# Performance work log

Hardware: AMD Instinct MI355X
Metric: run time of the kernel (lower is better)

Reference implementation:

```python
"""One inference step of a hybrid diffusion / flow-matching backbone (2 trunk layers).

Trunk (shared by both request groups, same parameter arrays):
  layer i uses token mixer (i mod 2): 0 -> bidirectional HGRN2 gated linear recurrence
  (chunkwise form), 1 -> chunked gMLP spatial-gating token MLP; every layer is followed by
  a squared-ReLU channel MLP.  Every sub-layer is pre-RMSNorm + adaLN (shift, scale, gate
  from SiLU(cond) through a per-layer linear map) with a gated residual add; final RMSNorm.
  Context tokens use cond = c_ctx (learned constant) and only read context tokens; latent
  tokens use cond = c.  The HGRN2 latent scans start from the final context scan state of
  the same direction; the chunk MLP treats context and latent as separate sequences.

Inputs:
  x_prompt   (BATCH, SEQ, D_MODEL)          context tokens of new requests (group i)
  x_sample   (DEC_BATCH, DEC_SEQ, D_MODEL)  noisy latent tokens, flattened GRID_W-wide grid (group ii)
  state_hgrn (DEC_BATCH, N_A, 2, H, DK, DV) cached final context scan states of every HGRN2
                                            layer (axis 2: 0 = forward, 1 = backward direction),
                                            for PAST_LEN context tokens
  c          (DEC_BATCH, D_MODEL)           conditioning vectors of the denoising requests
  c_ctx      (D_MODEL,)                     learned constant conditioning for context tokens
  + weights.
Outputs (tuple):
  y_prompt       (BATCH, SEQ, D_MODEL)
  y_sample       (DEC_BATCH, DEC_SEQ, D_MODEL)
  new_state_hgrn (BATCH, N_A, 2, H, DK, DV)  final context scan states of group (i)
"""
import jax, jax.numpy as jnp
from jax import lax

D_MODEL = 1024
BATCH = 16
SEQ = 256
DEPTH = 2
DEC_BATCH = 4
DEC_SEQ = 4096

GRID_W = 64
N_MIXERS = 2
N_A = (DEPTH + 1) // 2
N_B = DEPTH // 2
HG_HEADS = 8
HG_DK = D_MODEL // HG_HEADS
HG_DV = D_MODEL // HG_HEADS
SCAN_CHUNK = 64
MIX_CHUNK = 128
ROWS_PER_CHUNK = MIX_CHUNK // GRID_W
CM_GROUPS = 8
CM_GROUP_W = D_MODEL // CM_GROUPS
D_FF = 4 * D_MODEL
N_MOD = 6
EPS = 1e-6


def rmsnorm(x, g):
    xf = x.astype(jnp.float32)
    y = xf * lax.rsqrt(jnp.mean(xf * xf, axis=-1, keepdims=True) + EPS)
    return (y * g.astype(jnp.float32)).astype(x.dtype)


def layernorm(x, g, b):
    xf = x.astype(jnp.float32)
    mu = jnp.mean(xf, axis=-1, keepdims=True)
    var = jnp.mean(jnp.square(xf - mu), axis=-1, keepdims=True)
    y = (xf - mu) * lax.rsqrt(var + EPS) * g.astype(jnp.float32) + b.astype(jnp.float32)
    return y.astype(x.dtype)


def adaln(cvec, w, b):
    m = jax.nn.silu(cvec) @ w + b
    return [t[:, None, :] for t in jnp.split(m, N_MOD, axis=-1)]


def gla_scan(q, k, v, g, s0):
    """Chunkwise gated linear recurrence S_t = diag(exp(g_t)) S_{t-1} + k_t v_t^T, o_t = S_t^T q_t.
    q, k, g: (B, L, H, DK); v: (B, L, H, DV); s0: (B, H, DK, DV). Returns o (B, L, H, DV), S_L."""
    Bn, L, H, _ = q.shape
    DV = v.shape[-1]
    n = L // SCAN_CHUNK

    def to_chunks(a):
        return a.reshape(Bn, n, SCAN_CHUNK, a.shape[2], a.shape[3]).transpose(1, 0, 3, 2, 4)

    mask = jnp.tril(jnp.ones((SCAN_CHUNK, SCAN_CHUNK), dtype=bool))[:, :, None]

    def step(S, inp):
        qc, kc, vc, gc = inp
        b = jnp.cumsum(gc, axis=2)
        o = jnp.einsum('bhtk,bhkv->bhtv', qc * jnp.exp(b), S)
        diff = jnp.where(mask, b[:, :, :, None, :] - b[:, :, None, :, :], -jnp.inf)
        att = jnp.einsum('bhtk,bhsk,bhtsk->bhts', qc, kc, jnp.exp(diff))
        o = o + jnp.einsum('bhts,bhsv->bhtv', att, vc)
        b_last = b[:, :, -1:, :]
        S = jnp.exp(b_last[:, :, 0, :])[..., None] * S + jnp.einsum(
            'bhsk,bhsv->bhkv', kc * jnp.exp(b_last - b), vc)
        return S, o

    S, o = lax.scan(step, s0.astype(jnp.float32), (to_chunks(q), to_chunks(k), to_chunks(v), to_chunks(g)))
    o = o.transpose(1, 0, 3, 2, 4).reshape(Bn, L, H, DV)
    return o, S


def hgrn2_mixer(h, s0_fwd, s0_bwd, w_in, lb, onorm_g, w_out):
    """Bidirectional HGRN2. h (B, L, D); lb (2, H*DK) lower bounds per direction."""
    Bn, L, _ = h.shape
    z = h @ w_in
    zq, zff, zfb, zi, zg = jnp.split(z, 5, axis=-1)
    q = jax.nn.silu(zq.astype(jnp.float32)).reshape(Bn, L, HG_HEADS, HG_DK)
    v = zi.astype(jnp.float32).reshape(Bn, L, HG_HEADS, HG_DV)

    def gates(zf, lbd):
        f = lbd + (1.0 - lbd) * jax.nn.sigmoid(zf.astype(jnp.float32))
        return (1.0 - f).reshape(Bn, L, HG_HEADS, HG_DK), jnp.log(f).reshape(Bn, L, HG_HEADS, HG_DK)

    k_f, g_f = gates(zff, lb[0])
    k_b, g_b = gates(zfb, lb[1])
    o_f, s_f = gla_scan(q, k_f, v, g_f, s0_fwd)
    rev = lambda a: jnp.flip(a, axis=1)
    o_b, s_b = gla_scan(rev(q), rev(k_b), rev(v), rev(g_b), s0_bwd)
    o = o_f + rev(o_b)
    o = o * lax.rsqrt(jnp.mean(o * o, axis=-1, keepdims=True) + EPS) * onorm_g.astype(jnp.float32)
    o = o.reshape(Bn, L, D_MODEL) * jax.nn.silu(zg.astype(jnp.float32))
    return o.astype(h.dtype) @ w_out, s_f, s_b


def chunk_mlp_mixer(h, n_chunks, w_in, ln_g, ln_b, w_s, b_s, w_out):
    """gMLP spatial gating within chunks of MIX_CHUNK positions. h (B, L, D), L = n_chunks*MIX_CHUNK."""
    Bn, L, _ = h.shape
    z = jax.nn.gelu(h @ w_in)
    u, v = jnp.split(z, 2, axis=-1)
    v = layernorm(v, ln_g, ln_b).reshape(Bn, n_chunks, MIX_CHUNK, CM_GROUPS, CM_GROUP_W)
    s = jnp.einsum('gpq,bnqgc->bnpgc', w_s, v) + b_s.T[:, :, None]
    return (u * s.reshape(Bn, L, D_MODEL)) @ w_out


def sqrelu_mlp(h, w1, w2):
    return jnp.square(jax.nn.relu(h @ w1)) @ w2


def setup_inputs(seed: int = 0) -> dict:
    key = jax.random.key(seed)
    ks = jax.random.split(key, 24)
    nrm = lambda k, shape, s=1.0: jax.random.normal(k, shape, jnp.float32) * s
    D = D_MODEL
    return {
        "x_prompt": nrm(ks[0], (BATCH, SEQ, D)),
        "x_sample": nrm(ks[1], (DEC_BATCH, DEC_SEQ, D)),
        "state_hgrn": nrm(ks[2], (DEC_BATCH, N_A, 2, HG_HEADS, HG_DK, HG_DV), 0.5),
        "c": nrm(ks[3], (DEC_BATCH, D)),
        "c_ctx": nrm(ks[4], (D,)),
        "ada_w": nrm(ks[5], (DEPTH, D, N_MOD * D), 0.5 * D ** -0.5),
        "ada_b": nrm(ks[6], (DEPTH, N_MOD * D), 0.02),
        "norm_mix_g": 1.0 + nrm(ks[7], (DEPTH, D), 0.02),
        "norm_mlp_g": 1.0 + nrm(ks[8], (DEPTH, D), 0.02),
        "mlp_w1": nrm(ks[9], (DEPTH, D, D_FF), D ** -0.5),
        "mlp_w2": nrm(ks[10], (DEPTH, D_FF, D), D_FF ** -0.5),
        "hgrn_w_in": nrm(ks[11], (N_A, D, 5 * D), D ** -0.5),
        "hgrn_lb_logits": nrm(ks[12], (N_A + 1, 2, HG_HEADS * HG_DK)),
        "hgrn_onorm_g": 1.0 + nrm(ks[13], (N_A, HG_HEADS, HG_DV), 0.02),
        "hgrn_w_out": nrm(ks[14], (N_A, D, D), D ** -0.5),
        "cm_w_in": nrm(ks[15], (N_B, D, 2 * D), D ** -0.5),
        "cm_ln_g": 1.0 + nrm(ks[16], (N_B, D), 0.02),
        "cm_ln_b": nrm(ks[17], (N_B, D), 0.02),
        "cm_w_s": nrm(ks[18], (N_B, CM_GROUPS, MIX_CHUNK, MIX_CHUNK), MIX_CHUNK ** -0.5),
        "cm_b_s": 1.0 + nrm(ks[19], (N_B, CM_GROUPS, MIX_CHUNK), 0.02),
        "cm_w_out": nrm(ks[20], (N_B, D, D), D ** -0.5),
        "final_norm_g": 1.0 + nrm(ks[21], (D,), 0.02),
    }


def reference(x_prompt, x_sample, state_hgrn, c, c_ctx, ada_w, ada_b, norm_mix_g, norm_mlp_g,
              mlp_w1, mlp_w2, hgrn_w_in, hgrn_lb_logits, hgrn_onorm_g, hgrn_w_out,
              cm_w_in, cm_ln_g, cm_ln_b, cm_w_s, cm_b_s, cm_w_out, final_norm_g):
    ctx = x_prompt
    lat = x_sample
    n_ctx_batch, ctx_len, _ = ctx.shape
    rows = lat.shape[1] // GRID_W
    ctx_cond = c_ctx[None, :]
    lb_all = jnp.cumsum(jax.nn.softmax(hgrn_lb_logits.astype(jnp.float32), axis=0), axis=0)
    zero_state = jnp.zeros((n_ctx_batch, HG_HEADS, HG_DK, HG_DV), jnp.float32)
    new_states = []
    for i in range(DEPTH):
        j = i // N_MIXERS
        sh1c, sc1c, gt1c, sh2c, sc2c, gt2c = adaln(ctx_cond, ada_w[i], ada_b[i])
        sh1l, sc1l, gt1l, sh2l, sc2l, gt2l = adaln(c, ada_w[i], ada_b[i])
        h_ctx = rmsnorm(ctx, norm_mix_g[i]) * (1.0 + sc1c) + sh1c
        h_lat = rmsnorm(lat, norm_mix_g[i]) * (1.0 + sc1l) + sh1l
        if i % N_MIXERS == 0:
            o_ctx, s_f, s_b = hgrn2_mixer(h_ctx, zero_state, zero_state, hgrn_w_in[j], lb_all[j],
                                          hgrn_onorm_g[j], hgrn_w_out[j])
            o_lat, _, _ = hgrn2_mixer(h_lat, state_hgrn[:, j, 0], state_hgrn[:, j, 1], hgrn_w_in[j],
                                      lb_all[j], hgrn_onorm_g[j], hgrn_w_out[j])
            new_states.append(jnp.stack([s_f, s_b], axis=1).astype(x_prompt.dtype))
        else:
            o_ctx = chunk_mlp_mixer(h_ctx, ctx_len // MIX_CHUNK, cm_w_in[j], cm_ln_g[j], cm_ln_b[j],
                                    cm_w_s[j], cm_b_s[j], cm_w_out[j])
            o_lat = chunk_mlp_mixer(h_lat, rows // ROWS_PER_CHUNK, cm_w_in[j], cm_ln_g[j], cm_ln_b[j],
                                    cm_w_s[j], cm_b_s[j], cm_w_out[j])
        ctx = ctx + gt1c * o_ctx
        lat = lat + gt1l * o_lat
        h_ctx = rmsnorm(ctx, norm_mlp_g[i]) * (1.0 + sc2c) + sh2c
        h_lat = rmsnorm(lat, norm_mlp_g[i]) * (1.0 + sc2l) + sh2l
        ctx = ctx + gt2c * sqrelu_mlp(h_ctx, mlp_w1[i], mlp_w2[i])
        lat = lat + gt2l * sqrelu_mlp(h_lat, mlp_w1[i], mlp_w2[i])
    y_prompt = rmsnorm(ctx, final_norm_g)
    y_sample = rmsnorm(lat, final_norm_g)
    new_state_hgrn = jnp.stack(new_states, axis=1)
    return (y_prompt, y_sample, new_state_hgrn)
```

## Files before the change

kernel.hip:

```cpp
#include <hip/hip_runtime.h>
#include <cstdio>
#include <cstdint>

#ifndef MK_FAST_GEMM
#define MK_FAST_GEMM 1
#endif
#ifndef MK_SCAN_HYBRID
#define MK_SCAN_HYBRID 0
#endif
#ifndef MK_SCAN_DBG
#define MK_SCAN_DBG 0
#endif
#ifndef MK_FAST_SCAN
#define MK_FAST_SCAN 1
#endif
#ifndef MK_LAUNCH_PER_PHASE
#define MK_LAUNCH_PER_PHASE 0
#endif

#define GAS __attribute__((address_space(1)))
#define LAS __attribute__((address_space(3)))
typedef _Float16 h16;
typedef _Float16 h16x2 __attribute__((ext_vector_type(2)));
typedef _Float16 h16x4 __attribute__((ext_vector_type(4)));
typedef _Float16 h16x8 __attribute__((ext_vector_type(8)));
typedef float f32x2 __attribute__((ext_vector_type(2)));
typedef float f32x4 __attribute__((ext_vector_type(4)));
typedef unsigned u32x2 __attribute__((ext_vector_type(2)));
typedef unsigned u32x4 __attribute__((ext_vector_type(4)));
typedef unsigned short bf16_t;
typedef __bf16 bf16x2_t __attribute__((ext_vector_type(2)));

constexpr int D = 1024, M_CTX = 4096, M_LAT = 16384, M = M_CTX + M_LAT, FF = 4096, NCOND = 5, NH = 8, HD = 128;
constexpr int N_HIN = 5 * D, N_CIN = 2 * D;
constexpr float EPS = 1e-6f;
constexpr int NWAVES = 8, NTHREADS = 512, NPHASES = 14;
constexpr int LDS_BYTES = 147456, MISC_OFF = 131072 + 320;

constexpr size_t MiB = 1u << 20;
constexpr size_t WS_CTL = 0, CTL_ZERO_BYTES = 1 * MiB;
constexpr int CW_TMO = 0, CW_BAR = 1024, CW_MOD = 8192, CW_RSQ_A = CW_MOD + 2 * NCOND * 6 * D, CW_RSQ_B = CW_RSQ_A + M, CW_RSQ_C = CW_RSQ_B + M,
              CW_RSQ_D = CW_RSQ_C + M, CW_VS1 = CW_RSQ_D + M, CW_VS2 = CW_VS1 + M, CW_END = CW_VS2 + M;
static_assert((size_t)CW_END * 4 <= CTL_ZERO_BYTES, "ctl words");
constexpr size_t WS_VEC = 1 * MiB;
constexpr int VW_GN = 0  , VW_BMLP = VW_GN + 3 * NCOND * D  , VW_BCM = VW_BMLP + 2 * NCOND * FF  , VW_LB = VW_BCM + NCOND * N_CIN  , VW_END = VW_LB + 2 * D;
static_assert((size_t)VW_END * 4 <= MiB, "vec words");
constexpr size_t WS_W_HIN = 2 * MiB, WS_W_HOUT = 12 * MiB, WS_W_CIN = 14 * MiB, WS_W_COUT = 18 * MiB, WS_W_W1 = 20 * MiB  , WS_W_W2 = 36 * MiB  , WS_W_WS = 52 * MiB;
constexpr size_t WS_AY = 54 * MiB, WS_AX = 94 * MiB, WS_Q = 134 * MiB, WS_V = 174 * MiB, WS_G = 214 * MiB, WS_END = 254 * MiB;
constexpr size_t WS_HID = WS_AX;
constexpr size_t WS_U = WS_Q, WS_V2 = WS_V;
constexpr size_t ACT_BYTES = (size_t)M * D * 2;
static_assert(ACT_BYTES == 40 * MiB && WS_HID + (size_t)M * FF * 2 == WS_END, "map");

__device__ __forceinline__ float ex2(float x) { return __builtin_amdgcn_exp2f(x); }
__device__ __forceinline__ float rcpf(float x) { return __builtin_amdgcn_rcpf(x); }
__device__ __forceinline__ float sigmoidf_(float x) { return rcpf(1.0f + ex2(-1.4426950408889634f * x)); }
__device__ __forceinline__ float siluf_(float x) { return x * sigmoidf_(x); }
__device__ __forceinline__ float gelu_tanh(float x) { const float y = 0.7978845608028654f * (x + 0.044715f * x * x * x); const float t = 1.0f - 2.0f * rcpf(1.0f + ex2(2.885390081777927f * y)); return 0.5f * x * (1.0f + t); }
__device__ __forceinline__ float bf2f(bf16_t b) { return __uint_as_float((unsigned)b << 16); }
__device__ __forceinline__ unsigned pk_bf16(float lo, float hi) { f32x2 v = {lo, hi}; bf16x2_t b = __builtin_convertvector(v, bf16x2_t); return __builtin_bit_cast(unsigned, b); }
__device__ __forceinline__ unsigned pk_h16(float lo, float hi) { f32x2 v = {lo, hi}; h16x2 b = __builtin_convertvector(v, h16x2); return __builtin_bit_cast(unsigned, b); }
__device__ __forceinline__ void st_h16x4(h16* p, f32x4 v) { u32x2 w; w.x = pk_h16(v.x, v.y); w.y = pk_h16(v.z, v.w); *(u32x2*)p = w; }
__device__ __forceinline__ void st_bf16x4(bf16_t* p, f32x4 v) { u32x2 w; w.x = pk_bf16(v.x, v.y); w.y = pk_bf16(v.z, v.w); *(u32x2*)p = w; }
__device__ __forceinline__ float wave_sum(float v) {
#pragma unroll
    for (int o = 1; o < 64; o <<= 1) v += __shfl_xor(v, o);
    return v;
}
__device__ __forceinline__ int cond_of_row(int row) { return row < M_CTX ? 0 : 1 + ((row - M_CTX) >> 12); }

struct Args { const float* in[22]; float* out; unsigned char* ws; int ph_lo, ph_hi; };

struct Ctx {
    LAS unsigned char* lds;
    int tid, lane, wave, vcu, G;
    const float* const* in; float* out; unsigned char* ws;
    float* ctlf; float* vec;
};

struct EpiWin {
    static constexpr bool STATS = false;
    h16* Q; h16* ZF; h16* ZB; bf16_t* V; h16* Gt;
    __device__ __forceinline__ void apply(int row, int col, f32x4 a, float&, float&) const {
        const int grp = col >> 10, cc = col & 1023; const size_t off = (size_t)row * D + cc;
        if (grp == 0) { f32x4 s = {siluf_(a.x), siluf_(a.y), siluf_(a.z), siluf_(a.w)}; st_h16x4(Q + off, s); }
        else if (grp == 1) st_h16x4(ZF + off, a);
        else if (grp == 2) st_h16x4(ZB + off, a);
        else if (grp == 3) st_bf16x4(V + off, a);
        else { f32x4 s = {siluf_(a.x), siluf_(a.y), siluf_(a.z), siluf_(a.w)}; st_h16x4(Gt + off, s); }
    }
    __device__ __forceinline__ void commit(int, int, float, float) const {}
};
struct EpiRes {
    static constexpr bool STATS = true;
    const float* xp; const float* xs;
    float* out; const float* gate;
    const float* gn; h16* Aout;
    float* rsq;
    __device__ __forceinline__ void apply(int row, int col, f32x4 a, float&, float& s2) const {
        const int cond = cond_of_row(row); const size_t off = (size_t)row * D + col;
        const float* xo = xp ? (row < M_CTX ? xp + off : xs + (off - (size_t)M_CTX * D)) : out + off;
        const f32x4 x0 = *(const f32x4*)xo, g = *(const f32x4*)(gate + cond * 6 * D + col);
        const f32x4 xn = x0 + g * a;
        *(f32x4*)(out + off) = xn;
        s2 += (xn.x * xn.x + xn.y * xn.y) + (xn.z * xn.z + xn.w * xn.w);
        if (Aout) { const f32x4 gv = *(const f32x4*)(gn + cond * D + col); st_h16x4(Aout + off, xn * gv); }
    }
    __device__ __forceinline__ void commit(int row, int, float, float s2) const { atomicAdd(rsq + row, s2); }
};
struct EpiHid {
    static constexpr bool STATS = false;
    const float* rsq; const float* bias; h16* H;
    __device__ __forceinline__ void apply(int row, int col, f32x4 a, float&, float&) const {
        const int cond = cond_of_row(row); const float rstd = rsqrtf(rsq[row] * (1.0f / D) + EPS);
        const f32x4 b = *(const f32x4*)(bias + cond * FF + col);
        f32x4 z = a * rstd + b; z.x = fmaxf(z.x, 0.f); z.y = fmaxf(z.y, 0.f); z.z = fmaxf(z.z, 0.f); z.w = fmaxf(z.w, 0.f);
        st_h16x4(H + (size_t)row * FF + col, z * z);
    }
    __device__ __forceinline__ void commit(int, int, float, float) const {}
};
struct EpiCin {
    static constexpr bool STATS = true;
    const float* rsq; const float* bias; h16* U; h16* V2; float* vs1; float* vs2;
    __device__ __forceinline__ void apply(int row, int col, f32x4 a, float& s1, float& s2) const {
        const int cond = cond_of_row(row); const float rstd = rsqrtf(rsq[row] * (1.0f / D) + EPS);
        const f32x4 b = *(const f32x4*)(bias + cond * N_CIN + col);
        f32x4 z = a * rstd + b; z.x = gelu_tanh(z.x); z.y = gelu_tanh(z.y); z.z = gelu_tanh(z.z); z.w = gelu_tanh(z.w);
        if (col < D) st_h16x4(U + (size_t)row * D + col, z);
        else { st_h16x4(V2 + (size_t)row * D + (col - D), z); s1 += (z.x + z.y) + (z.z + z.w); s2 += (z.x * z.x + z.y * z.y) + (z.z * z.z + z.w * z.w); }
    }
    __device__ __forceinline__ void commit(int row, int col, float s1, float s2) const { if (col >= D) { atomicAdd(vs1 + row, s1); atomicAdd(vs2 + row, s2); } }
};

template <class Epi>
__device__ __forceinline__ void naive_gemm_phase(const Ctx& C, const h16* A, const h16* Wt, int Mr, int N, int K, const Epi& E) {
    LAS float* As = (LAS float*)C.lds; LAS float* Bs = As + 16 * 132;
    const int tid = C.tid, ty = tid >> 5, tx = tid & 31;
    const int ntn = N / 128, ntiles = (Mr / 128) * ntn;
    for (int t = C.vcu; t < ntiles; t += C.G) {
        const int pm = t / ntn, pn = t % ntn;
        f32x4 acc[8];
#pragma unroll
        for (int i = 0; i < 8; ++i) acc[i] = (f32x4){0.f, 0.f, 0.f, 0.f};
        const int r = tid >> 2, kk = (tid & 3) * 4;
        const h16* ap = A + (size_t)(pm * 128 + r) * K + kk; const h16* bp = Wt + (size_t)(pn * 128 + r) * K + kk;
        for (int k0 = 0; k0 < K; k0 += 16) {
            const h16x4 a = *(const h16x4*)(ap + k0), b = *(const h16x4*)(bp + k0);
            __syncthreads();
#pragma unroll
            for (int j = 0; j < 4; ++j) { As[(kk + j) * 132 + r] = (float)a[j]; Bs[(kk + j) * 132 + r] = (float)b[j]; }
            __syncthreads();
#pragma unroll 2
            for (int k = 0; k < 16; ++k) {
                const f32x4 a0 = *(LAS f32x4*)(As + k * 132 + ty * 8), a1 = *(LAS f32x4*)(As + k * 132 + ty * 8 + 4), bv = *(LAS f32x4*)(Bs + k * 132 + tx * 4);
                acc[0] += a0.x * bv; acc[1] += a0.y * bv; acc[2] += a0.z * bv; acc[3] += a0.w * bv;
                acc[4] += a1.x * bv; acc[5] += a1.y * bv; acc[6] += a1.z * bv; acc[7] += a1.w * bv;
            }
        }
// ... 406 lines not shown
#pragma unroll
              for (int j = 0; j < 8; ++j) { const h16x2 hz = __builtin_bit_cast(h16x2, raw.z[j]); f0[j] = lb0 + (1.f - lb0) * sigmoidf_((float)hz.x); f1[j] = lb1 + (1.f - lb1) * sigmoidf_((float)hz.y); k0[j] = 1.f - f0[j]; k1[j] = 1.f - f1[j]; }
              float tot0, tot1;
              if (sg < 4) { e0[7] = 1.f; e1[7] = 1.f;
#pragma unroll
                  for (int j = 6; j >= 0; --j) { e0[j] = e0[j + 1] * f0[j + 1]; e1[j] = e1[j + 1] * f1[j + 1]; }
                  tot0 = e0[0] * f0[0]; tot1 = e1[0] * f1[0];
              } else { e0[0] = f0[0]; e1[0] = f1[0];
#pragma unroll
                  for (int j = 1; j < 8; ++j) { e0[j] = e0[j - 1] * f0[j]; e1[j] = e1[j - 1] * f1[j]; }
                  tot0 = e0[7]; tot1 = e1[7]; }
              *(LAS f32x2*)(lds + L_SEG + (sg * 128 + 2 * lane) * 4) = (f32x2){tot0, tot1};
            }
            FS_BAR();
            { float em0 = 1.f, em1 = 1.f, el0 = 1.f, el1 = 1.f, o0 = 1.f, o1 = 1.f;
#pragma unroll
              for (int s2 = 0; s2 < 8; ++s2) { const f32x2 t = *(const LAS f32x2*)(lds + L_SEG + (s2 * 128 + 2 * lane) * 4);
                  if (s2 < 4) { em0 *= t.x; em1 *= t.y; if (s2 > sg) { o0 *= t.x; o1 *= t.y; } } else { el0 *= t.x; el1 *= t.y; if (s2 < sg) { o0 *= t.x; o1 *= t.y; } } }
              float kh0[8], kh1[8];
#pragma unroll
              for (int j = 0; j < 8; ++j) { const h16x2 hq = __builtin_bit_cast(h16x2, raw.q[j]); const float q0 = (float)hq.x, q1 = (float)hq.y;
                  const float r0 = e0[j] * o0, r1 = e1[j] * o1; float qt0, qt1, kt0, kt1;
                  if (sg < 4) { qt0 = q0 * rcpf(fmaxf(r0, TINY)); qt1 = q1 * rcpf(fmaxf(r1, TINY)); kt0 = k0[j] * r0; kt1 = k1[j] * r1; }
                  else { qt0 = q0 * r0; qt1 = q1 * r1; kt0 = k0[j] * rcpf(fmaxf(r0, TINY)); kt1 = k1[j] * rcpf(fmaxf(r1, TINY)); }
                  kh0[j] = kt0 * el0; kh1[j] = kt1 * el1;
                  const int p = 8 * sg + j;
                  *(LAS unsigned*)(lds + L_Q + p * QS + lane * 4) = pk_bf16(qt0, qt1); *(LAS unsigned*)(lds + L_K + p * QS + lane * 4) = pk_bf16(kt0, kt1); }
              write_kt_vt(lds, kh0, kh1, raw, sg, lane);
              if (sg == 0) { *(LAS f32x2*)(lds + L_EM + 2 * lane * 4) = (f32x2){em0, em1}; *(LAS f32x2*)(lds + L_ET + 2 * lane * 4) = (f32x2){em0 * el0, em1 * el1}; }
            }
            FS_BAR();
            if (c + 1 < nc) load_raw<true>(raw, rQ, rZ, rV, dir ? base + T - 64 * (c + 2) : base + 64 * (c + 1), dir, h, sg, lane);
            __builtin_amdgcn_sched_barrier(0);
#pragma unroll
            for (int kt = 0; kt < 8; ++kt) { const f32x4 em = *(const LAS f32x4*)(lds + L_EM + (16 * kt + 4 * fq) * 4); const f32x4 sv = S[kt] * em;
                u32x2 w; w.x = pk_bf16(sv.x, sv.y); w.y = pk_bf16(sv.z, sv.w); *(LAS u32x2*)(lds + L_ST + (16 * wave + fr) * SS + (16 * kt + 4 * fq) * 2) = w; }
            __builtin_amdgcn_sched_barrier(0);
            { const int pt = wave >> 1;
#pragma unroll
              for (int e = 0; e < 2; ++e) { const int ppt = 2 * (wave & 1) + e; f32x4 a = (f32x4){0.f, 0.f, 0.f, 0.f};
#pragma unroll
                  for (int ks = 0; ks < 4; ++ks) { const b16x8 A = ldf(lds + L_K + (16 * ppt + fr) * QS + ks * 64 + fq * 16), B = ldf(lds + L_Q + (16 * pt + fr) * QS + ks * 64 + fq * 16); a = FS_MFMA(A, B, a); }
                  const int p = 16 * pt + fr, pp = 16 * ppt + 4 * fq;
                  a.x = (pp + 0 <= p) ? a.x : 0.f; a.y = (pp + 1 <= p) ? a.y : 0.f; a.z = (pp + 2 <= p) ? a.z : 0.f; a.w = (pp + 3 <= p) ? a.w : 0.f;
                  u32x2 w; w.x = pk_bf16(a.x, a.y); w.y = pk_bf16(a.z, a.w); *(LAS u32x2*)(lds + L_P + p * TS + pp * 2) = w; } }
            __builtin_amdgcn_sched_barrier(0);
            FS_BAR();
            f32x4 o[4];
#pragma unroll
            for (int pt = 0; pt < 4; ++pt) o[pt] = (f32x4){0.f, 0.f, 0.f, 0.f};
#pragma unroll
            for (int ks = 0; ks < 4; ++ks) { const b16x8 A = ldf(lds + L_ST + (16 * wave + fr) * SS + ks * 64 + fq * 16);
#pragma unroll
                for (int pt = 0; pt < 4; ++pt) { const b16x8 B = ldf(lds + L_Q + (16 * pt + fr) * QS + ks * 64 + fq * 16); o[pt] = FS_MFMA(A, B, o[pt]); } }
#pragma unroll
            for (int ks = 0; ks < 2; ++ks) { const b16x8 A = ldf(lds + L_VT + (16 * wave + fr) * TS + ks * 64 + fq * 16);
#pragma unroll
                for (int pt = 0; pt < 4; ++pt) { const b16x8 B = ldf(lds + L_P + (16 * pt + fr) * TS + ks * 64 + fq * 16); o[pt] = FS_MFMA(A, B, o[pt]); } }
            __builtin_amdgcn_sched_barrier(0);
            if (!dir || DBG == 2 || DBG == 3) {
                if (DBG != 3) {
#pragma unroll
                for (int pt = 0; pt < 4; ++pt) { u32x2 w; w.x = pk_h16(o[pt].x, o[pt].y); w.y = pk_h16(o[pt].z, o[pt].w);
                    __builtin_amdgcn_raw_buffer_store_b64(w, rX, voX, (unsigned)((cbase + (dir ? 48 - 16 * pt : 16 * pt)) * D + h * HD) * 2u, 0); }
                }
                state_update(lds, S, wave, fr, fq);
                FS_BAR();
            } else {
                h16x4 of[4], gg[4];
#pragma unroll
                for (int pt = 0; pt < 4; ++pt) { const unsigned so = (unsigned)((cbase + 48 - 16 * pt) * D + h * HD) * 2u;
                    of[pt] = __builtin_bit_cast(h16x4, __builtin_amdgcn_raw_buffer_load_b64(rX, voX, so, 0)); gg[pt] = __builtin_bit_cast(h16x4, __builtin_amdgcn_raw_buffer_load_b64(rG, voX, so, 0)); }
#pragma unroll
                for (int pt = 0; pt < 4; ++pt) {
                    o[pt].x += (float)of[pt].x; o[pt].y += (float)of[pt].y; o[pt].z += (float)of[pt].z; o[pt].w += (float)of[pt].w;
                    float ss = (o[pt].x * o[pt].x + o[pt].y * o[pt].y) + (o[pt].z * o[pt].z + o[pt].w * o[pt].w);
                    ss += __shfl_xor(ss, 16); ss += __shfl_xor(ss, 32);
                    if (fq == 0) *(LAS float*)(lds + L_RED + (wave * 64 + 16 * pt + fr) * 4) = ss; }
                state_update(lds, S, wave, fr, fq);
                FS_BAR();
                const f32x4 ogv = *(const f32x4*)(og + 16 * wave + 4 * fq);
#pragma unroll
                for (int pt = 0; pt < 4; ++pt) { const int p = 16 * pt + fr; float ss = 0.f;
#pragma unroll
                    for (int w2 = 0; w2 < 8; ++w2) ss += *(const LAS float*)(lds + L_RED + (w2 * 64 + p) * 4);
                    const float rs = rsqrtf(ss * (1.0f / HD) + EPS);
                    f32x4 r; r.x = o[pt].x * rs * ogv.x * (float)gg[pt].x; r.y = o[pt].y * rs * ogv.y * (float)gg[pt].y; r.z = o[pt].z * rs * ogv.z * (float)gg[pt].z; r.w = o[pt].w * rs * ogv.w * (float)gg[pt].w;
                    if (DBG == 5) { r.x = o[pt].x * rs; r.y = o[pt].y * rs; r.z = o[pt].z * rs; r.w = o[pt].w * rs; }
                    if (DBG == 6) { r = o[pt]; }
                    u32x2 w; w.x = pk_h16(r.x, r.y); w.y = pk_h16(r.z, r.w);
                    __builtin_amdgcn_raw_buffer_store_b64(w, rX, voX, (unsigned)((cbase + 48 - 16 * pt) * D + h * HD) * 2u, 0); }
                FS_BAR();
            }
        }
        if (seq < 16 && (DBG == 0 || DBG == 3)) { float* so = C.out + (size_t)M * D + ((((size_t)seq * 2 + dir) * NH + h) * HD) * HD;
#pragma unroll
            for (int kt = 0; kt < 8; ++kt) { float* sp = so + (size_t)(16 * kt + 4 * fq) * HD + 16 * wave + fr; sp[0] = S[kt].x; sp[HD] = S[kt].y; sp[2 * HD] = S[kt].z; sp[3 * HD] = S[kt].w; } }
        asm volatile("s_waitcnt vmcnt(0)" ::: "memory");
        __syncthreads();
    }
}
template <int DBG>
__device__ __forceinline__ void passC_item(const Ctx& C, int seq, int h, int t0, int T, int jsup) {
    if (DBG != 2 && DBG < 4) passC_dir<DBG, 0>(C, seq, h, t0, T, jsup);
    if (DBG != 1) passC_dir<DBG, 1>(C, seq, h, t0, T, jsup);
}
__device__ __forceinline__ void passC_phase(const Ctx& C) {
    for (int it = C.vcu; it < 256 + 128; it += C.G) {
        if (it < 256) passC_item<0>(C, 16 + (it >> 6), (it >> 3) & 7, (it & 7) * TSUP, TSUP, it & 7);
        else { const int i2 = it - 256; passC_item<0>(C, i2 >> 3, i2 & 7, 0, 256, 0); }
    }
}
#undef FS_MFMA
#undef FS_BAR
}

__device__ __forceinline__ void naive_spatial_phase(const Ctx& C) {
    LAS float* As = (LAS float*)C.lds; LAS float* Bs = As + 16 * 132;
    unsigned char* ws = C.ws; const int tid = C.tid, ty = tid >> 5, tx = tid & 31;
    const h16* U = (const h16*)(ws + WS_U); const h16* V2 = (const h16*)(ws + WS_V2); const h16* Wsp = (const h16*)(ws + WS_W_WS); h16* AX = (h16*)(ws + WS_AX);
    const float* vs1 = C.ctlf + CW_VS1; const float* vs2 = C.ctlf + CW_VS2; const float* lng = C.in[16]; const float* lnb = C.in[17]; const float* bs = C.in[19];
    for (int item = C.vcu; item < (M / 128) * 8; item += C.G) {
        const int ch = item >> 3, g = item & 7, r0 = ch * 128;
        f32x4 acc[8];
#pragma unroll
        for (int i = 0; i < 8; ++i) acc[i] = (f32x4){0.f, 0.f, 0.f, 0.f};
        const int r = tid >> 2, kk = (tid & 3) * 4;
        for (int k0 = 0; k0 < 128; k0 += 16) {
            const h16x4 a = *(const h16x4*)(Wsp + ((size_t)g * 128 + r) * 128 + k0 + kk);
            const int qq = tid >> 5, c4 = (tid & 31) * 4, qrow = r0 + k0 + qq;
            const h16x4 vr = *(const h16x4*)(V2 + (size_t)qrow * D + g * 128 + c4);
            const float mu = vs1[qrow] * (1.0f / D), var = vs2[qrow] * (1.0f / D) - mu * mu, rs = rsqrtf(var + EPS);
            const f32x4 lg = *(const f32x4*)(lng + g * 128 + c4), lb = *(const f32x4*)(lnb + g * 128 + c4);
            f32x4 vn; vn.x = ((float)vr.x - mu) * rs * lg.x + lb.x; vn.y = ((float)vr.y - mu) * rs * lg.y + lb.y; vn.z = ((float)vr.z - mu) * rs * lg.z + lb.z; vn.w = ((float)vr.w - mu) * rs * lg.w + lb.w;
            __syncthreads();
#pragma unroll
            for (int j = 0; j < 4; ++j) As[(kk + j) * 132 + r] = (float)a[j];
            *(LAS f32x4*)(Bs + qq * 132 + c4) = vn;
            __syncthreads();
#pragma unroll 2
            for (int k = 0; k < 16; ++k) {
                const f32x4 a0 = *(LAS f32x4*)(As + k * 132 + ty * 8), a1 = *(LAS f32x4*)(As + k * 132 + ty * 8 + 4), bv = *(LAS f32x4*)(Bs + k * 132 + tx * 4);
                acc[0] += a0.x * bv; acc[1] += a0.y * bv; acc[2] += a0.z * bv; acc[3] += a0.w * bv;
                acc[4] += a1.x * bv; acc[5] += a1.y * bv; acc[6] += a1.z * bv; acc[7] += a1.w * bv;
            }
        }
#pragma unroll
        for (int i = 0; i < 8; ++i) { const int p = ty * 8 + i; const size_t off = (size_t)(r0 + p) * D + g * 128 + tx * 4;
            const h16x4 u = *(const h16x4*)(U + off); const float b = bs[g * 128 + p];
            f32x4 o; o.x = (float)u.x * (acc[i].x + b); o.y = (float)u.y * (acc[i].y + b); o.z = (float)u.z * (acc[i].z + b); o.w = (float)u.w * (acc[i].w + b);
            st_h16x4(AX + off, o); }
    }
    __syncthreads();
}

__device__ __forceinline__ void final_norm_phase(const Ctx& C) {
    const int gw = C.vcu * NWAVES + C.wave, NGW = C.G * NWAVES, lane = C.lane;
    const float* rsq = C.ctlf + CW_RSQ_D; const float* g = C.in[21];
    for (int row = gw; row < M; row += NGW) {
        const float rstd = rsqrtf(rsq[row] * (1.0f / D) + EPS); float* xr = C.out + (size_t)row * D;
#pragma unroll
        for (int j = 0; j < 4; ++j) { const int col = j * 256 + lane * 4; const f32x4 v = *(const f32x4*)(xr + col), gg = *(const f32x4*)(g + col); *(f32x4*)(xr + col) = v * rstd * gg; }
    }
}


#define XB_TMO      128
#define XB_XCNT(j)  (256  + 64 * (j))
#define XB_XSUB(j)  (1280 + 64 * (j))
#define XB_XGEN(j)  (2304 + 64 * (j))
#define XB_TOP      3328
#define XB_TOPGEN   3392
#define XCD_BAR_WORDS 3456
#define XB_SPIN_CAP (1u << 20)
__device__ __forceinline__ unsigned xb_ld(unsigned* p)              { return __hip_atomic_load(p, __ATOMIC_RELAXED, __HIP_MEMORY_SCOPE_AGENT); }
__device__ __forceinline__ unsigned xb_add(unsigned* p, unsigned v) { return __hip_atomic_fetch_add(p, v, __ATOMIC_RELAXED, __HIP_MEMORY_SCOPE_AGENT); }
__device__ __forceinline__ unsigned xb_xcc_id() { return (unsigned)__builtin_amdgcn_s_getreg((3 << 11) | 20) & 0xFu; }
#define XB_SPIN(cond, bar) do { unsigned _sp = 0; while (cond) { __builtin_amdgcn_s_sleep(1); \
    if ((++_sp & 255u) == 0u) { if (xb_ld(&(bar)[XB_TMO])) break; if (_sp > XB_SPIN_CAP) { atomicAdd(&(bar)[XB_TMO], 1u); break; } } } } while (0)
struct XcdBarrier { unsigned* bar; unsigned x; volatile LAS unsigned* st; };
__device__ __forceinline__ XcdBarrier xcd_barrier_post(unsigned* bar, volatile LAS unsigned* st) {
    XcdBarrier b; b.bar = bar; b.x = xb_xcc_id(); b.st = st;
    if (threadIdx.x == 0) (void)xb_add(&bar[XB_XCNT(b.x)], 1u);
    return b;
}
__device__ __forceinline__ void xcd_barrier_complete(unsigned* bar, unsigned x, unsigned& nloc, unsigned& nx) {
    const unsigned G = gridDim.x * gridDim.y * gridDim.z;
    unsigned sum, cnt, mine, sp = 0u;
    for (;;) {
        sum = 0u; cnt = 0u; mine = 0u;
#pragma unroll
        for (unsigned j = 0; j < 16; ++j) { const unsigned c = xb_ld(&bar[XB_XCNT(j)]); sum += c; cnt += (c > 0u) ? 1u : 0u; mine = (j == x) ? c : mine; }
        if (sum == G) break;
        __builtin_amdgcn_s_sleep(1);
        if ((++sp & 255u) == 0u) { if (xb_ld(&bar[XB_TMO])) break; if (sp > XB_SPIN_CAP) { atomicAdd(&bar[XB_TMO], 1u); break; } }
    }
    nloc = mine > 0u ? mine : 1u; nx = cnt > 0u ? cnt : 1u;
}
__device__ __forceinline__ void xcd_barrier(const XcdBarrier& b) {
    asm volatile("s_waitcnt vmcnt(0)" ::: "memory");
    __syncthreads();
    if (threadIdx.x == 0) {
        unsigned* bar = b.bar;
        __builtin_amdgcn_s_waitcnt(0);
        unsigned nloc = b.st[0], nx = b.st[1];
        if (nloc == 0u) { xcd_barrier_complete(bar, b.x, nloc, nx); b.st[0] = nloc; b.st[1] = nx; }
        const unsigned old = xb_add(&bar[XB_XSUB(b.x)], 1u);
        const unsigned gen = old / nloc;
        if (old + 1u == (gen + 1u) * nloc) {
            __builtin_amdgcn_fence(__ATOMIC_RELEASE, "agent");
            asm volatile("s_waitcnt vmcnt(0)" ::: "memory");
            const unsigned og = xb_add(&bar[XB_TOP], 1u);
            const unsigned tg = og / nx;
            if (og + 1u == (tg + 1u) * nx) xb_add(&bar[XB_TOPGEN], 1u);
            else XB_SPIN(xb_ld(&bar[XB_TOPGEN]) == tg, bar);
            __builtin_amdgcn_fence(__ATOMIC_ACQUIRE, "agent");
            xb_add(&bar[XB_XGEN(b.x)], 1u);
            asm volatile("s_waitcnt vmcnt(0)" ::: "memory");
        } else {
            XB_SPIN(xb_ld(&bar[XB_XGEN(b.x)]) == gen, bar);
            __builtin_amdgcn_fence(__ATOMIC_ACQUIRE, "agent");
            asm volatile("s_waitcnt vmcnt(0)" ::: "memory");
        }
    }
    __syncthreads();
}

__global__ void __launch_bounds__(NTHREADS, 2) fwd_kernel(Args args) {
    extern __shared__ __attribute__((aligned(16))) unsigned char lds_raw[];
    Ctx C;
    C.lds = (LAS unsigned char*)lds_raw;
    C.tid = threadIdx.x; C.lane = C.tid & 63; C.wave = __builtin_amdgcn_readfirstlane(C.tid >> 6);
    C.G = gridDim.x; { const int bx = blockIdx.x; C.vcu = (C.G % 8 == 0) ? (bx % 8) * (C.G / 8) + bx / 8 : bx; }
    C.in = args.in; C.out = args.out; C.ws = args.ws;
    C.ctlf = (float*)(args.ws + WS_CTL); C.vec = (float*)(args.ws + WS_VEC);
    unsigned char* ws = args.ws;
    const int lo = args.ph_lo, hi = args.ph_hi;
    float* mod = C.ctlf + CW_MOD;
    h16* AX = (h16*)(ws + WS_AX); h16* AY = (h16*)(ws + WS_AY); h16* HID = (h16*)(ws + WS_HID);
    volatile LAS unsigned* MISC = (volatile LAS unsigned*)(C.lds + MISC_OFF);
    if (C.tid < 32) MISC[C.tid] = 0u;
    __syncthreads();
    XcdBarrier bar = xcd_barrier_post((unsigned*)C.ctlf + CW_BAR, MISC + 8);
#if MK_FAST_GEMM
#define GEMM_PHASE(PERM, A, W, Mr, N, K, E) fast_gemm_phase<decltype(E), PERM>(C, A, W, Mr, N, K, E)
#else
#define GEMM_PHASE(PERM, A, W, Mr, N, K, E) naive_gemm_phase(C, A, W, Mr, N, K, E)
#endif
#define IN(k) (lo <= (k) && (k) < hi)
#define SEAM(k) do { if (IN(k) && IN((k) + 1)) xcd_barrier(bar); } while (0)
    if (IN(0)) { phase0(C); SEAM(0); }
    if (IN(1)) { phase1(C); SEAM(1); }
    if (IN(2)) { EpiWin E{(h16*)(ws + WS_Q), (h16*)C.out, (h16*)C.out + (size_t)M * D, (bf16_t*)(ws + WS_V), (h16*)(ws + WS_G)};
        GEMM_PHASE(true, AX, (const h16*)(ws + WS_W_HIN), M, N_HIN, D, E); SEAM(2); }
#if MK_SCAN_DBG
    if (IN(3)) { naive_scan_phase(C); SEAM(3); }
    if (IN(4)) { for (int it = C.vcu; it < 128; it += C.G) fs::passC_item<MK_SCAN_DBG>(C, it >> 3, it & 7, 0, 256, 0); xcd_barrier(bar); naive_combine_phase(C); SEAM(4); }
#elif MK_SCAN_HYBRID
    if (IN(3)) { naive_scan_phase(C); SEAM(3); }
    if (IN(4)) { naive_combine_phase(C); for (int it = C.vcu; it < 128; it += C.G) fs::passC_item<0>(C, it >> 3, it & 7, 0, 256, 0); SEAM(4); }
#elif MK_FAST_SCAN
    if (IN(3)) { fs::passA_phase(C); SEAM(3); }
    if (IN(4)) { fs::passC_phase(C); SEAM(4); }
#else
    if (IN(3)) { naive_scan_phase(C); SEAM(3); }
    if (IN(4)) { naive_combine_phase(C); SEAM(4); }
#endif
    if (IN(5)) { EpiRes E{C.in[0], C.in[1], C.out, mod + 2 * D, C.vec + VW_GN, AY, C.ctlf + CW_RSQ_A};
        GEMM_PHASE(false, AX, (const h16*)(ws + WS_W_HOUT), M, D, D, E); SEAM(5); }
    if (IN(6)) { EpiHid E{C.ctlf + CW_RSQ_A, C.vec + VW_BMLP, HID};
        GEMM_PHASE(true, AY, (const h16*)(ws + WS_W_W1), M, FF, D, E); SEAM(6); }
    if (IN(7)) { EpiRes E{nullptr, nullptr, C.out, mod + 5 * D, C.vec + VW_GN + NCOND * D, AY, C.ctlf + CW_RSQ_B};
        GEMM_PHASE(false, HID, (const h16*)(ws + WS_W_W2), M, D, FF, E); SEAM(7); }
    if (IN(8)) { EpiCin E{C.ctlf + CW_RSQ_B, C.vec + VW_BCM, (h16*)(ws + WS_U), (h16*)(ws + WS_V2), C.ctlf + CW_VS1, C.ctlf + CW_VS2};
        GEMM_PHASE(true, AY, (const h16*)(ws + WS_W_CIN), M, N_CIN, D, E); SEAM(8); }
    if (IN(9)) { naive_spatial_phase(C); SEAM(9); }
    if (IN(10)) { EpiRes E{nullptr, nullptr, C.out, mod + (size_t)NCOND * 6 * D + 2 * D, C.vec + VW_GN + 2 * NCOND * D, AY, C.ctlf + CW_RSQ_C};
        GEMM_PHASE(false, AX, (const h16*)(ws + WS_W_COUT), M, D, D, E); SEAM(10); }
    if (IN(11)) { EpiHid E{C.ctlf + CW_RSQ_C, C.vec + VW_BMLP + NCOND * FF, HID};
        GEMM_PHASE(true, AY, (const h16*)(ws + WS_W_W1 + 8 * MiB), M, FF, D, E); SEAM(11); }
    if (IN(12)) { EpiRes E{nullptr, nullptr, C.out, mod + (size_t)NCOND * 6 * D + 5 * D, nullptr, nullptr, C.ctlf + CW_RSQ_D};
        GEMM_PHASE(false, HID, (const h16*)(ws + WS_W_W2 + 8 * MiB), M, D, FF, E); SEAM(12); }
    if (IN(13)) { final_norm_phase(C); }
#undef IN
#undef SEAM
}


extern "C" void kernel_launch(void* const* d_in, const int* in_sizes, int n_in, void* d_out, int out_size, void* d_ws, size_t ws_size, hipStream_t stream) {
    static int grid = 0;
    if (grid == 0) {
        if (n_in != 22 || ws_size < WS_END) { fprintf(stderr, "kernel_launch: unexpected shapes (n_in %d, ws %zu)\n", n_in, ws_size); grid = -1; return; }
        int dev = 0, cus = 0;
        if (hipGetDevice(&dev) != hipSuccess || hipDeviceGetAttribute(&cus, hipDeviceAttributeMultiprocessorCount, dev) != hipSuccess) { grid = -1; return; }
        if (hipFuncSetAttribute((const void*)fwd_kernel, hipFuncAttributeMaxDynamicSharedMemorySize, LDS_BYTES) != hipSuccess) { fprintf(stderr, "kernel_launch: hipFuncSetAttribute failed\n"); grid = -1; return; }
        grid = cus;
    }
    if (grid < 0) return;
    (void)hipMemsetAsync((char*)d_ws + WS_CTL, 0, CTL_ZERO_BYTES, stream);
    Args a{};
    for (int i = 0; i < 22; ++i) a.in[i] = (const float*)d_in[i];
    a.out = (float*)d_out; a.ws = (unsigned char*)d_ws;
#if MK_LAUNCH_PER_PHASE
    for (int p = 0; p < NPHASES; ++p) { a.ph_lo = p; a.ph_hi = p + 1; hipLaunchKernelGGL(fwd_kernel, dim3(grid), dim3(NTHREADS), LDS_BYTES, stream, a); }
#else
    a.ph_lo = 0; a.ph_hi = NPHASES; hipLaunchKernelGGL(fwd_kernel, dim3(grid), dim3(NTHREADS), LDS_BYTES, stream, a);
#endif
}
```

Measured before the change: 1.906 ms.

## Replace naive spatial-gating phase with MFMA tile kernel using LDS-staged weights

```diff
diff --git a/kernel.hip b/kernel.hip
--- a/kernel.hip
+++ b/kernel.hip
@@ -4,6 +4,9 @@
 
 #ifndef MK_FAST_GEMM
 #define MK_FAST_GEMM 1
+#endif
+#ifndef MK_FAST_SPATIAL
+#define MK_FAST_SPATIAL 1
 #endif
 #ifndef MK_SCAN_HYBRID
 #define MK_SCAN_HYBRID 0
@@ -716,6 +719,61 @@
             st_h16x4(AX + off, o); }
     }
     __syncthreads();
+}
+
+
+namespace sp {
+constexpr int RS = 272;
+constexpr int L_W = 0, L_V = L_W + 128 * RS, L_ST = L_V + 128 * RS, L_END = L_ST + 128 * 8;
+typedef fs::rsrc_t rsrc_t;
+__device__ __forceinline__ void spatial_phase(const Ctx& C) {
+    LAS unsigned char* lds = C.lds; const int tid = C.tid, wave = C.wave, lane = C.lane, fr = lane & 15, fq = lane >> 4;
+    const int nitems = (M / 128) * 8;
+    if (C.vcu >= nitems) return;
+    const int g = C.vcu & 7;
+    const rsrc_t rV = fs::mk_rsrc(C.ws + WS_V2, ACT_BYTES), rU = fs::mk_rsrc(C.ws + WS_U, ACT_BYTES), rX = fs::mk_rsrc(C.ws + WS_AX, ACT_BYTES);
+    const float* vs1 = C.ctlf + CW_VS1; const float* vs2 = C.ctlf + CW_VS2;
+    { const h16* Wg = (const h16*)(C.ws + WS_W_WS) + (size_t)g * 128 * 128;
+#pragma unroll
+      for (int i = 0; i < 4; ++i) { const int idx = tid + 512 * i, row = idx >> 4, c16 = idx & 15; *(LAS u32x4*)(lds + L_W + row * RS + c16 * 16) = *(const u32x4*)(Wg + row * 128 + c16 * 8); } }
+    const f32x2 lg = *(const f32x2*)(C.in[16] + g * 128 + 2 * lane), lbn = *(const f32x2*)(C.in[17] + g * 128 + 2 * lane);
+    const unsigned voV = (unsigned)(g * 128 + 2 * lane) * 2u, voX = (unsigned)(fr * D + g * 128 + 16 * wave + 4 * fq) * 2u;
+    for (int item = C.vcu; item < nitems; item += C.G) {
+        const int r0 = (item >> 3) * 128;
+        unsigned raw[16];
+#pragma unroll
+        for (int j = 0; j < 16; ++j) raw[j] = __builtin_amdgcn_raw_buffer_load_b32(rV, voV, (unsigned)((r0 + 16 * wave + j) * D) * 2u, 0);
+        if (tid < 128) { const float mu = vs1[r0 + tid] * (1.0f / D), var = vs2[r0 + tid] * (1.0f / D) - mu * mu; *(LAS f32x2*)(lds + L_ST + tid * 8) = (f32x2){mu, rsqrtf(var + EPS)}; }
+        asm volatile("s_waitcnt lgkmcnt(0)" ::: "memory"); __builtin_amdgcn_s_barrier(); asm volatile("" ::: "memory");
+        { float a0[16], a1[16];
+#pragma unroll
+          for (int j = 0; j < 16; ++j) { const f32x2 st = *(const LAS f32x2*)(lds + L_ST + (16 * wave + j) * 8); const h16x2 hv = __builtin_bit_cast(h16x2, raw[j]);
+              a0[j] = ((float)hv.x - st.x) * st.y * lg.x + lbn.x; a1[j] = ((float)hv.y - st.x) * st.y * lg.y + lbn.y; }
+          u32x4 w0, w1, w2, w3;
+          w0.x = pk_h16(a0[0], a0[1]); w0.y = pk_h16(a0[2], a0[3]); w0.z = pk_h16(a0[4], a0[5]); w0.w = pk_h16(a0[6], a0[7]);
+          w1.x = pk_h16(a0[8], a0[9]); w1.y = pk_h16(a0[10], a0[11]); w1.z = pk_h16(a0[12], a0[13]); w1.w = pk_h16(a0[14], a0[15]);
+          w2.x = pk_h16(a1[0], a1[1]); w2.y = pk_h16(a1[2], a1[3]); w2.z = pk_h16(a1[4], a1[5]); w2.w = pk_h16(a1[6], a1[7]);
+          w3.x = pk_h16(a1[8], a1[9]); w3.y = pk_h16(a1[10], a1[11]); w3.z = pk_h16(a1[12], a1[13]); w3.w = pk_h16(a1[14], a1[15]);
+          *(LAS u32x4*)(lds + L_V + (2 * lane) * RS + wave * 32) = w0; *(LAS u32x4*)(lds + L_V + (2 * lane) * RS + wave * 32 + 16) = w1;
+          *(LAS u32x4*)(lds + L_V + (2 * lane + 1) * RS + wave * 32) = w2; *(LAS u32x4*)(lds + L_V + (2 * lane + 1) * RS + wave * 32 + 16) = w3; }
+        asm volatile("s_waitcnt lgkmcnt(0)" ::: "memory"); __builtin_amdgcn_s_barrier(); asm volatile("" ::: "memory");
+        h16x4 uu[8]; float bsv[8];
+#pragma unroll
+        for (int pt = 0; pt < 8; ++pt) { uu[pt] = __builtin_bit_cast(h16x4, __builtin_amdgcn_raw_buffer_load_b64(rU, voX, (unsigned)((r0 + 16 * pt) * D) * 2u, 0)); bsv[pt] = C.in[19][g * 128 + 16 * pt + fr]; }
+        f32x4 acc[8];
+#pragma unroll
+        for (int pt = 0; pt < 8; ++pt) acc[pt] = (f32x4){0.f, 0.f, 0.f, 0.f};
+#pragma unroll
+        for (int ks = 0; ks < 4; ++ks) { const h16x8 A = *(const LAS h16x8*)(lds + L_V + (16 * wave + fr) * RS + ks * 64 + fq * 16);
+#pragma unroll
+            for (int pt = 0; pt < 8; ++pt) { const h16x8 B = *(const LAS h16x8*)(lds + L_W + (16 * pt + fr) * RS + ks * 64 + fq * 16); acc[pt] = __builtin_amdgcn_mfma_f32_16x16x32_f16(A, B, acc[pt], 0, 0, 0); } }
+#pragma unroll
+        for (int pt = 0; pt < 8; ++pt) { const float b = bsv[pt];
+            u32x2 w; w.x = pk_h16((float)uu[pt].x * (acc[pt].x + b), (float)uu[pt].y * (acc[pt].y + b)); w.y = pk_h16((float)uu[pt].z * (acc[pt].z + b), (float)uu[pt].w * (acc[pt].w + b));
+            __builtin_amdgcn_raw_buffer_store_b64(w, rX, voX, (unsigned)((r0 + 16 * pt) * D) * 2u, 0); }
+        asm volatile("s_waitcnt lgkmcnt(0)" ::: "memory"); __builtin_amdgcn_s_barrier(); asm volatile("" ::: "memory");
+    }
+}
 }
 
 __device__ __forceinline__ void final_norm_phase(const Ctx& C) {
@@ -838,7 +896,11 @@
         GEMM_PHASE(false, HID, (const h16*)(ws + WS_W_W2), M, D, FF, E); SEAM(7); }
     if (IN(8)) { EpiCin E{C.ctlf + CW_RSQ_B, C.vec + VW_BCM, (h16*)(ws + WS_U), (h16*)(ws + WS_V2), C.ctlf + CW_VS1, C.ctlf + CW_VS2};
         GEMM_PHASE(true, AY, (const h16*)(ws + WS_W_CIN), M, N_CIN, D, E); SEAM(8); }
+#if MK_FAST_SPATIAL
+    if (IN(9)) { sp::spatial_phase(C); __syncthreads(); SEAM(9); }
+#else
     if (IN(9)) { naive_spatial_phase(C); SEAM(9); }
+#endif
     if (IN(10)) { EpiRes E{nullptr, nullptr, C.out, mod + (size_t)NCOND * 6 * D + 2 * D, C.vec + VW_GN + 2 * NCOND * D, AY, C.ctlf + CW_RSQ_C};
         GEMM_PHASE(false, AX, (const h16*)(ws + WS_W_COUT), M, D, D, E); SEAM(10); }
     if (IN(11)) { EpiHid E{C.ctlf + CW_RSQ_C, C.vec + VW_BMLP + NCOND * FF, HID};
```

Measured after the change: 1.827 ms. 4.1% less time.
